# Performance work log

Measured on AMD Instinct MI355X. Metric: run time of the kernel, lower is better.

## Reference

```python
import math
import jax, jax.numpy as jnp
from jax import lax
import numpy as np

D_MODEL = 1024
BATCH = 32
SEQ = 256
DEPTH = 2
DEC_BATCH = 2
DEC_SEQ = 1024
PAST_LEN = 256

GRID_W = 64
MLA_HEADS = 6
MLA_NOPE = 64
MLA_ROPE = 32
MLA_QK = MLA_NOPE + MLA_ROPE
MLA_V = 64
Q_LORA = 256
KV_LORA = 128
NA_HEADS = 6
NA_HD = 64
NA_KR = 8
NA_KW = 16
DF_HEADS = 4
DF_HD = 64
DF_QK = 32

MLA_W = MLA_HEADS * MLA_V
NA_W = NA_HEADS * NA_HD
DF_W = DF_HEADS * DF_HD
MIX_W = MLA_W + NA_W + DF_W
SPLIT_SIZES = (Q_LORA, KV_LORA, MLA_ROPE, NA_W, NA_W, NA_W, DF_W, DF_W, DF_W)
IN_COLS = Q_LORA + KV_LORA + MLA_ROPE + 3 * NA_W + 3 * DF_W
D_FF = -(-8 * D_MODEL // (3 * 256)) * 256
ROPE_BASE = 10000.0
EPS = 1e-6
Q_BLOCK = 128
NEG = -1e30


def _rms(x, g):
    xf = x.astype(jnp.float32)
    y = xf * lax.rsqrt(jnp.mean(xf * xf, axis=-1, keepdims=True) + EPS)
    return (y * g.astype(jnp.float32)).astype(x.dtype)


def _rms_pairs(x, g):
    s = x.shape
    return _rms(x.reshape(s[:-1] + (2, DF_QK)), g).reshape(s)


def _heads(t, n):
    b, l, _ = t.shape
    return t.reshape(b, l, n, -1).transpose(0, 2, 1, 3)


def _merge(t):
    b, h, l, d = t.shape
    return t.transpose(0, 2, 1, 3).reshape(b, l, h * d)


def _axial_rope(length, rot_dim):
    t = jnp.arange(length)
    row = (t // GRID_W).astype(jnp.float32)
    col = (t % GRID_W).astype(jnp.float32)
    n = rot_dim // 4
    inv = 1.0 / (ROPE_BASE ** (jnp.arange(n, dtype=jnp.float32) * 2.0 / (rot_dim // 2)))
    ar = row[:, None] * inv
    ac = col[:, None] * inv
    ang = jnp.concatenate([ar, ar, ac, ac], axis=-1)
    return jnp.cos(ang), jnp.sin(ang)


def _rotate_axial(x):
    xs = x.reshape(x.shape[:-1] + (2, 2, -1))
    x1, x2 = xs[..., 0, :], xs[..., 1, :]
    return jnp.stack([-x2, x1], axis=-2).reshape(x.shape)


def _apply_rope(x, cos, sin):
    xf = x.astype(jnp.float32)
    return (xf * cos + _rotate_axial(xf) * sin).astype(x.dtype)


def _rope_tail(x, cos, sin):
    return jnp.concatenate([x[..., :MLA_NOPE], _apply_rope(x[..., MLA_NOPE:], cos, sin)], axis=-1)


def _rope_pairs(x, cos, sin):
    s = x.shape
    xr = x.reshape(s[:-1] + (2, DF_QK))
    return _apply_rope(xr, cos[:, None], sin[:, None]).reshape(s)


def _over_query_blocks(fn, q):
    b, h, l, d = q.shape
    qb = math.gcd(l, Q_BLOCK)
    nb = l // qb
    blocks = q.reshape(b, h, nb, qb, d).transpose(2, 0, 1, 3, 4)
    out = lax.map(fn, blocks)
    return out.transpose(1, 2, 0, 3, 4).reshape(b, h, l, out.shape[-1])


def _softmax_attend(q, k, v, scale):
    def blk(qb):
        s = jnp.einsum('bhqd,bhkd->bhqk', qb, k).astype(jnp.float32) * scale
        p = jax.nn.softmax(s, axis=-1).astype(v.dtype)
        return jnp.einsum('bhqk,bhkd->bhqd', p, v)
    return _over_query_blocks(blk, q)


def _diff_lambda(lp, lam_init):
    f = lambda a: a.astype(jnp.float32)
    return (jnp.exp(jnp.sum(f(lp['df_lq1']) * f(lp['df_lk1'])))
            - jnp.exp(jnp.sum(f(lp['df_lq2']) * f(lp['df_lk2']))) + lam_init)


def _diff_attend(q, k, v, lp, lam_init):
    scale = DF_QK ** -0.5
    lam = _diff_lambda(lp, lam_init)
    k1, k2 = k[..., :DF_QK], k[..., DF_QK:]

    def blk(qb):
        s1 = jnp.einsum('bhqd,bhkd->bhqk', qb[..., :DF_QK], k1).astype(jnp.float32) * scale
        s2 = jnp.einsum('bhqd,bhkd->bhqk', qb[..., DF_QK:], k2).astype(jnp.float32) * scale
        p = jax.nn.softmax(s1, axis=-1) - lam * jax.nn.softmax(s2, axis=-1)
        return jnp.einsum('bhqk,bhkd->bhqd', p.astype(v.dtype), v)
    o = _over_query_blocks(blk, q)
    return _rms(o, lp['g_df_sub']) * (1.0 - lam_init)


def _neighbourhood_attend(q, k, v, k_ctx, v_ctx, rpb):
    b, h, L, d = q.shape
    rows = L // GRID_W
    kr = min(NA_KR, rows)
    kw = NA_KW
    r = jnp.arange(rows)
    cidx = jnp.arange(GRID_W)
    row_idx = jnp.clip(r - kr // 2, 0, rows - kr)[:, None] + jnp.arange(kr)[None, :]
    col_start = jnp.clip(cidx - kw // 2, 0, GRID_W - kw)
    in_win = (cidx[None, :] >= col_start[:, None]) & (cidx[None, :] < col_start[:, None] + kw)
    rel_r = row_idx - r[:, None] + (NA_KR - 1)
    rel_c = jnp.clip(cidx[None, :] - cidx[:, None], -(kw - 1), kw - 1) + (kw - 1)
    bias = rpb[:, rel_r[:, None, :, None], rel_c[None, :, None, :]]
    qg = q.reshape(b, h, rows, GRID_W, d)
    kg = k.reshape(b, h, rows, GRID_W, d)[:, :, row_idx]
    vg = v.reshape(b, h, rows, GRID_W, d)[:, :, row_idx]
    scale = d ** -0.5
    s_win = jnp.einsum('bhrqd,bhrjkd->bhrqjk', qg, kg).astype(jnp.float32) * scale + bias[None].astype(jnp.float32)
    s_win = jnp.where(in_win[:, None, :], s_win, NEG)
    s_ctx = jnp.einsum('bhrqd,bhcd->bhrqc', qg, k_ctx).astype(jnp.float32) * scale
    n_win = kr * GRID_W
    p = jax.nn.softmax(jnp.concatenate([s_win.reshape(b, h, rows, GRID_W, n_win), s_ctx], axis=-1), axis=-1).astype(v.dtype)
    p_win = p[..., :n_win].reshape(b, h, rows, GRID_W, kr, GRID_W)
    o = (jnp.einsum('bhrqjk,bhrjkd->bhrqd', p_win, vg)
         + jnp.einsum('bhrqc,bhcd->bhrqd', p[..., n_win:], v_ctx))
    return o.reshape(b, h, L, d)


def _modulation(cvec, w_mod, b_mod):
    m = jax.nn.silu(cvec) @ w_mod + b_mod
    return jnp.split(m[:, None, :], 6, axis=-1)


def _split_in(z):
    idx = np.cumsum(SPLIT_SIZES)[:-1].tolist()
    return jnp.split(z, idx, axis=-1)


def _mixer_front(x, mod, lp):
    sh, sc = mod[0], mod[1]
    h = _rms(x, lp['g_mix']) * (1.0 + sc) + sh
    cq, ckv, krope, na_q, na_k, na_v, df_q, df_k, df_v = _split_in(h @ lp['w_in'])
    q_mla = _rms(_heads(_rms(cq, lp['g_qa']) @ lp['w_uq'], MLA_HEADS), lp['g_mla_q'])
    ckv_n = _rms(ckv, lp['g_kva'])
    q_na = _rms(_heads(na_q, NA_HEADS), lp['g_na_q'])
    k_na = _rms(_heads(na_k, NA_HEADS), lp['g_na_k'])
    v_na = _heads(na_v, NA_HEADS)
    q_df = _rms_pairs(_heads(df_q, DF_HEADS), lp['g_df_q'])
    k_df = _rms_pairs(_heads(df_k, DF_HEADS), lp['g_df_k'])
    v_df = _heads(df_v, DF_HEADS)
    return q_mla, ckv_n, krope, q_na, k_na, v_na, q_df, k_df, v_df


def _mla_keys(ckv_n, krope, lp):
    kv = _heads(ckv_n @ lp['w_ukv'], MLA_HEADS)
    b, h, l, _ = kv.shape
    kr = jnp.broadcast_to(krope[:, None], (b, h, l, MLA_ROPE))
    k = _rms(jnp.concatenate([kv[..., :MLA_NOPE], kr], axis=-1), lp['g_mla_k'])
    return k, kv[..., MLA_NOPE:]


def _finish(x, o_mla, o_na, o_df, mod, lp):
    mix = jnp.concatenate([_merge(o_mla), _merge(o_na), _merge(o_df)], axis=-1) @ lp['w_out']
    x = x + mod[2] * mix
    h = _rms(x, lp['g_ffn']) * (1.0 + mod[4]) + mod[3]
    ffn = (jax.nn.silu(h @ lp['w_gate']) * (h @ lp['w_up'])) @ lp['w_down']
    return x + mod[5] * ffn


def _context_layer(x, mod, lp, lam_init):
    q_mla, ckv_n, krope, q_na, k_na, v_na, q_df, k_df, v_df = _mixer_front(x, mod, lp)
    k_mla, v_mla = _mla_keys(ckv_n, krope, lp)
    o_mla = _softmax_attend(q_mla, k_mla, v_mla, MLA_QK ** -0.5)
    o_na = _softmax_attend(q_na, k_na, v_na, NA_HD ** -0.5)
    o_df = _diff_attend(q_df, k_df, v_df, lp, lam_init)
    return _finish(x, o_mla, o_na, o_df, mod, lp), (ckv_n, krope, k_na, v_na, k_df, v_df)


def _latent_layer(x, mod, lp, lam_init, ctx):
    ckv_c, krope_c, k_na_c, v_na_c, k_df_c, v_df_c = ctx
    L = x.shape[1]
    cos_m, sin_m = _axial_rope(L, MLA_ROPE)
    cos_d, sin_d = _axial_rope(L, DF_QK)
    q_mla, ckv_n, krope, q_na, k_na, v_na, q_df, k_df, v_df = _mixer_front(x, mod, lp)
    q_mla = _rope_tail(q_mla, cos_m, sin_m)
    k_lat, v_lat = _mla_keys(ckv_n, krope, lp)
    k_lat = _rope_tail(k_lat, cos_m, sin_m)
    k_ctx, v_ctx = _mla_keys(ckv_c, krope_c, lp)
    o_mla = _softmax_attend(q_mla, jnp.concatenate([k_ctx, k_lat], axis=2),
                            jnp.concatenate([v_ctx, v_lat], axis=2), MLA_QK ** -0.5)
    o_na = _neighbourhood_attend(q_na, k_na, v_na, k_na_c, v_na_c, lp['na_rpb'])
    q_df = _rope_pairs(q_df, cos_d, sin_d)
    k_df = _rope_pairs(k_df, cos_d, sin_d)
    o_df = _diff_attend(q_df, jnp.concatenate([k_df_c, k_df], axis=2),
                        jnp.concatenate([v_df_c, v_df], axis=2), lp, lam_init)
    return _finish(x, o_mla, o_na, o_df, mod, lp)


def setup_inputs(seed: int = 0) -> dict:
    key = jax.random.key(seed)
    ks = jax.random.split(key, 36)
    f32 = jnp.float32
    nrm = lambda k, shape, s: jax.random.normal(k, shape, f32) * s
    gain = lambda k, shape: 1.0 + 0.05 * jax.random.normal(k, shape, f32)
    return {
        'x_prompt': nrm(ks[0], (BATCH, SEQ, D_MODEL), 1.0),
        'x_sample': nrm(ks[1], (DEC_BATCH, DEC_SEQ, D_MODEL), 1.0),
        'cache_mla_ckv': nrm(ks[2], (DEC_BATCH, DEPTH, PAST_LEN, KV_LORA), 1.0),
        'cache_mla_krope': nrm(ks[3], (DEC_BATCH, DEPTH, PAST_LEN, MLA_ROPE), 1.0),
        'cache_na_k': nrm(ks[4], (DEC_BATCH, DEPTH, NA_HEADS, PAST_LEN, NA_HD), 1.0),
        'cache_na_v': nrm(ks[5], (DEC_BATCH, DEPTH, NA_HEADS, PAST_LEN, NA_HD), 1.0),
        'cache_df_k': nrm(ks[6], (DEC_BATCH, DEPTH, DF_HEADS, PAST_LEN, 2 * DF_QK), 1.0),
        'cache_df_v': nrm(ks[7], (DEC_BATCH, DEPTH, DF_HEADS, PAST_LEN, DF_HD), 1.0),
        'c': nrm(ks[8], (DEC_BATCH, D_MODEL), 1.0),
        'c_ctx': nrm(ks[9], (D_MODEL,), 1.0),
        'w_mod': nrm(ks[10], (DEPTH, D_MODEL, 6 * D_MODEL), 0.5 * D_MODEL ** -0.5),
        'b_mod': nrm(ks[11], (DEPTH, 6 * D_MODEL), 0.01),
        'g_mix': gain(ks[12], (DEPTH, D_MODEL)),
        'w_in': nrm(ks[13], (DEPTH, D_MODEL, IN_COLS), D_MODEL ** -0.5),
        'g_qa': gain(ks[14], (DEPTH, Q_LORA)),
        'w_uq': nrm(ks[15], (DEPTH, Q_LORA, MLA_HEADS * MLA_QK), Q_LORA ** -0.5),
        'g_kva': gain(ks[16], (DEPTH, KV_LORA)),
        'w_ukv': nrm(ks[17], (DEPTH, KV_LORA, MLA_HEADS * (MLA_NOPE + MLA_V)), KV_LORA ** -0.5),
# ... rest of the reference not shown
```

## Files before the change

### kernel.hip

```cpp
#include <hip/hip_runtime.h>
#include <hip/hip_cooperative_groups.h>
#include <cstdio>
#include <cstdint>
namespace cg = cooperative_groups;

typedef unsigned short u16;
typedef __attribute__((ext_vector_type(8))) short bf16x8;
typedef __attribute__((ext_vector_type(4))) float f32x4;
typedef __attribute__((ext_vector_type(16))) float f32x16;
typedef __attribute__((ext_vector_type(4))) unsigned u32x4;

#define DI __device__ __forceinline__

constexpr int D = 1024;
constexpr int TCTX = 8192;
constexpr int TLAT = 2048;
constexpr int T = TCTX + TLAT;
constexpr int NIN = 2560;
constexpr int DFF = 2816;
constexpr int NGU = 2 * DFF;
constexpr float EPS = 1e-6f;
constexpr int NKL = 1280;

constexpr size_t OUT_YP = 0;
// ... 691 lines not shown
            v[bj][0] = acc[ai][bj][m][0] * rstd * g0;
            v[bj][1] = acc[ai][bj][m][1] * rstd * g1;
          }
          if (!is_ctx) {
            const float pos = ra ? (float)(s & 63) : (float)(s >> 6);
#pragma unroll
            for (int bj = 0; bj < 2; ++bj)
#pragma unroll
              for (int n = 0; n < 2; ++n)
#pragma unroll
                for (int e = 0; e < 4; ++e) {
                  const int i = 4 * n + e;
                  const float inv = (i == 0) ? 1.0f : (i == 1) ? 0.31622776601683794f : (i == 2) ? 0.1f : (i == 3) ? 0.031622776601683794f
                                  : (i == 4) ? 0.01f : (i == 5) ? 0.0031622776601683794f : (i == 6) ? 0.001f : 0.00031622776601683794f;
                  const float ang = pos * inv;
                  const float cs = __cosf(ang), sn = __sinf(ang);
                  const float x = v[bj][n][e];
                  const float partner = __shfl_xor(x, 16);
                  v[bj][n][e] = x * cs + (half ? partner : -partner) * sn;
                }
          }
          if (isq) {
            u16* qp = p.qdf + (size_t)t * 256 + hd * 64 + c8;
            st_bf8(qp, v[0][0], v[0][1]); st_bf8(qp + 32, v[1][0], v[1][1]);
          } else if (is_ctx) {
            float* op = p.out + OUT_DFK + ((size_t)((b * 2 + l) * 4 + hd) * 256 + s) * 64 + c8;
            st_nt4(op, v[0][0]); st_nt4(op + 4, v[0][1]); st_nt4(op + 32, v[1][0]); st_nt4(op + 36, v[1][1]);
            u16* kp = p.kdf_c + (size_t)(b * 4 + hd) * (256 * 64);
            st_bf8(kp + kf_off(s, c8, 4), v[0][0], v[0][1]); st_bf8(kp + kf_off(s, 32 + c8, 4), v[1][0], v[1][1]);
          } else {
            u16* kp = p.kdf_l + (size_t)l * (2 * 4 * NKL * 64) + (size_t)(b * 4 + hd) * (NKL * 64);
            st_bf8(kp + kf_off(256 + s, c8, 4), v[0][0], v[0][1]); st_bf8(kp + kf_off(256 + s, 32 + c8, 4), v[1][0], v[1][1]);
          }
        }
    } else {
#pragma unroll
      for (int ai = 0; ai < 2; ++ai)
#pragma unroll
        for (int m = 0; m < 4; ++m) {
          asm volatile("" ::: "memory");
          const int t = r0 + ai * 128 + m * 16, s = s0 + ai * 128 + m * 16;
          float* kp = p.krope + (size_t)t * 32 + c8;
          *(f32x4*)(kp) = acc[ai][0][m][0]; *(f32x4*)(kp + 4) = acc[ai][0][m][1];
          if (is_ctx) {
            float* op = p.out + OUT_KROPE + ((size_t)(b * 2 + l) * 256 + s) * 32 + c8;
            st_nt4(op, acc[ai][0][m][0]); st_nt4(op + 4, acc[ai][0][m][1]);
          }
        }
    }
  }
};

template <int WHICH  >
struct EpiRes {
  const Params& p; int l;
  DI void operator()(const AccT& acc, const pg8::Unit& u, int wr, int wc, int fr, int fq) const {
    const int cond = u.pm < 32 ? 0 : 1 + ((u.pm - 32) >> 2);
    const int c0 = u.pn * 256 + wc * 64 + 8 * fq;
    const float* gate = p.mod + (size_t)((l * 3 + cond) * 6 + (WHICH == 0 ? 2 : 5)) * D + c0;
    f32x4 gv[2][2];
#pragma unroll
    for (int bj = 0; bj < 2; ++bj)
#pragma unroll
      for (int n = 0; n < 2; ++n) gv[bj][n] = *(const f32x4*)(gate + bj * 32 + 4 * n);
    u16* dsth = (WHICH == 0) ? p.xa : p.xb;
    const bool to_out = (WHICH == 1 && l == 1);
#pragma unroll
    for (int ai = 0; ai < 2; ++ai)
#pragma unroll
      for (int mh = 0; mh < 2; ++mh) {
        f32x4 xi[2][2][2];
#pragma unroll
        for (int mm = 0; mm < 2; ++mm) {
          const int m = mh * 2 + mm;
          const int t = u.pm * 256 + ai * 128 + wr * 64 + m * 16 + fr;
          const ResSrc xin = (WHICH == 0) ? xrow_in(p, l, t) : xa_row(p, t);
#pragma unroll
          for (int bj = 0; bj < 2; ++bj)
#pragma unroll
            for (int n = 0; n < 2; ++n) xi[mm][bj][n] = res_ld4(xin, c0 + bj * 32 + 4 * n);
        }
#pragma unroll
        for (int mm = 0; mm < 2; ++mm) {
          const int m = mh * 2 + mm;
          const int t = u.pm * 256 + ai * 128 + wr * 64 + m * 16 + fr;
          if (to_out) {
            float* xo = p.out + (size_t)t * D + c0;
#pragma unroll
            for (int bj = 0; bj < 2; ++bj)
#pragma unroll
              for (int n = 0; n < 2; ++n) st_nt4(xo + bj * 32 + 4 * n, xi[mm][bj][n] + gv[bj][n] * acc[ai][bj][m][n]);
          } else {
            u16* xo = dsth + (size_t)t * D + c0;
#pragma unroll
            for (int bj = 0; bj < 2; ++bj)
              st_bf8(xo + bj * 32, xi[mm][bj][0] + gv[bj][0] * acc[ai][bj][m][0], xi[mm][bj][1] + gv[bj][1] * acc[ai][bj][m][1]);
          }
        }
      }
  }
};

struct EpiGU {
  const Params& p;
  DI void operator()(const AccT& acc, const pg8::Unit& u, int wr, int wc, int fr, int fq) const {
    const int f0 = u.pn * 128 + wc * 32 + 8 * fq;
#pragma unroll
    for (int ai = 0; ai < 2; ++ai)
#pragma unroll
      for (int m = 0; m < 4; ++m) {
        const int t = u.pm * 256 + ai * 128 + wr * 64 + m * 16 + fr;
        f32x4 o[2];
#pragma unroll
        for (int n = 0; n < 2; ++n)
#pragma unroll
          for (int e = 0; e < 4; ++e) {
            const float gvv = acc[ai][0][m][n][e], uv = acc[ai][1][m][n][e];
            o[n][e] = gvv / (1.f + __expf(-gvv)) * uv;
          }
        st_bf8(p.act + (size_t)t * DFF + f0, o[0], o[1]);
      }
  }
};

DI void mla_q_load(const Params& p, int l, int tb, bf16x8 (&bfr)[16], float& rstd) {
  const int lane = TIDX & 63, l31 = lane & 31, hh = lane >> 5;
  const int tok = tb * 32 + l31;
  const float* cqrow = p.cq + (size_t)tok * 256;
  const float* gq = p.g_qa + l * 256;
  float ss = 0.f;
#pragma unroll
  for (int ks = 0; ks < 16; ++ks) {
    const int k = ks * 16 + 8 * hh;
    const float4 a = *(const float4*)(cqrow + k), b2 = *(const float4*)(cqrow + k + 4);
    const float4 ga = *(const float4*)(gq + k), gb = *(const float4*)(gq + k + 4);
    ss += a.x * a.x + a.y * a.y + a.z * a.z + a.w * a.w + b2.x * b2.x + b2.y * b2.y + b2.z * b2.z + b2.w * b2.w;
    bfr[ks] = pack8(a.x * ga.x, a.y * ga.y, a.z * ga.z, a.w * ga.w, b2.x * gb.x, b2.y * gb.y, b2.z * gb.z, b2.w * gb.w);
  }
  ss += __shfl_xor(ss, 32);
  rstd = rsqrtf(ss * (1.f / 256.f) + EPS);
}

DI void mla_q_compute(const Params& p, int l, int tb, int h, const LAS unsigned char* wl, const bf16x8 (&bfr)[16], float rstd) {
  const int lane = TIDX & 63, l31 = lane & 31, hh = lane >> 5;
  const int tok = tb * 32 + l31;
  float4 gq2[3][4];
#pragma unroll
  for (int nt = 0; nt < 3; ++nt)
#pragma unroll
    for (int gi = 0; gi < 4; ++gi) gq2[nt][gi] = *(const float4*)(p.g_mla_q + l * 96 + nt * 32 + 8 * gi + 4 * hh);
  f32x16 acc[3];
  const LAS unsigned char* W = wl + lane * 16;
#pragma unroll
  for (int nt = 0; nt < 3; ++nt) {
#pragma unroll
    for (int r = 0; r < 16; ++r) acc[nt][r] = 0.f;
#pragma unroll
    for (int ks = 0; ks < 16; ++ks) {
      const bf16x8 wf = *(const LAS bf16x8*)(W + (nt * 16 + ks) * 1024);
      acc[nt] = mfma32(wf, bfr[ks], acc[nt]);
    }
  }
  float s2 = 0.f;
#pragma unroll
  for (int nt = 0; nt < 3; ++nt)
#pragma unroll
    for (int r = 0; r < 16; ++r) { acc[nt][r] *= rstd; s2 += acc[nt][r] * acc[nt][r]; }
  s2 += __shfl_xor(s2, 32);
  const float rstd2 = rsqrtf(s2 * (1.f / 96.f) + EPS) * 0.14724444602590306f;
#pragma unroll
  for (int nt = 0; nt < 3; ++nt)
#pragma unroll
    for (int gi = 0; gi < 4; ++gi) {
      const float4 gg = gq2[nt][gi];
      acc[nt][4 * gi + 0] *= rstd2 * gg.x; acc[nt][4 * gi + 1] *= rstd2 * gg.y;
      acc[nt][4 * gi + 2] *= rstd2 * gg.z; acc[nt][4 * gi + 3] *= rstd2 * gg.w;
    }
  if (tok >= TCTX) rope32(acc[2], (tok - TCTX) & 1023, hh);
  u16* qo = p.qmla + (size_t)tok * 576 + h * 96 + 4 * hh;
#pragma unroll
  for (int nt = 0; nt < 3; ++nt)
#pragma unroll
    for (int gi = 0; gi < 4; ++gi)
      st_bf4(qo + nt * 32 + 8 * gi, acc[nt][4 * gi], acc[nt][4 * gi + 1], acc[nt][4 * gi + 2], acc[nt][4 * gi + 3]);
}

struct KvRow { const float* csrc; const float* krsrc; int b, s; bool is_tok, is_ctx; };
DI KvRow kv_row(const Params& p, int l, int rb) {
  const int lane = TIDX & 63, l31 = lane & 31;
  const int row = rb * 32 + l31;
  KvRow r;
  r.is_tok = row < T;
  r.is_ctx = row < TCTX;
  if (r.is_tok) {
    r.csrc = p.ckv + (size_t)row * 128;
    r.krsrc = p.krope + (size_t)row * 32;
    if (r.is_ctx) { r.b = row >> 8; r.s = row & 255; }
    else { r.b = (row - TCTX) >> 10; r.s = (row - TCTX) & 1023; }
  } else {
    const int rr = row - T;
    r.b = rr >> 8; r.s = rr & 255;
    r.csrc = p.cache_mla_ckv + ((size_t)(r.b * 2 + l) * 256 + r.s) * 128;
    r.krsrc = p.cache_mla_krope + ((size_t)(r.b * 2 + l) * 256 + r.s) * 32;
  }
  return r;
}

DI void mla_kv_load(const Params& p, int l, int rb, bf16x8 (&bfr)[8], float& rstd) {
  const int lane = TIDX & 63, hh = lane >> 5;
  const KvRow R = kv_row(p, l, rb);
  const float* gk = p.g_kva + l * 128;
  float ss = 0.f;
#pragma unroll
  for (int ks = 0; ks < 8; ++ks) {
    const int k = ks * 16 + 8 * hh;
    const float4 a = *(const float4*)(R.csrc + k), b2 = *(const float4*)(R.csrc + k + 4);
    float4 ga = make_float4(1.f, 1.f, 1.f, 1.f), gb = ga;
    if (R.is_tok) { ga = *(const float4*)(gk + k); gb = *(const float4*)(gk + k + 4); }
    ss += a.x * a.x + a.y * a.y + a.z * a.z + a.w * a.w + b2.x * b2.x + b2.y * b2.y + b2.z * b2.z + b2.w * b2.w;
    bfr[ks] = pack8(a.x * ga.x, a.y * ga.y, a.z * ga.z, a.w * ga.w, b2.x * gb.x, b2.y * gb.y, b2.z * gb.z, b2.w * gb.w);
  }
  ss += __shfl_xor(ss, 32);
  rstd = R.is_tok ? rsqrtf(ss * (1.f / 128.f) + EPS) : 1.f;
}

DI void mla_kv_compute(const Params& p, int l, int rb, int h, const LAS unsigned char* wl, const bf16x8 (&bfr)[8], float rstd) {
  const int lane = TIDX & 63, hh = lane >> 5;
  const KvRow R = kv_row(p, l, rb);
  const bool is_tok = R.is_tok, is_ctx = R.is_ctx;
  const int b = R.b, s = R.s;
  const float* gk = p.g_kva + l * 128;
  f32x16 kr;
#pragma unroll
  for (int gi = 0; gi < 4; ++gi) {
    const float4 v = *(const float4*)(R.krsrc + 8 * gi + 4 * hh);
    kr[4 * gi] = v.x; kr[4 * gi + 1] = v.y; kr[4 * gi + 2] = v.z; kr[4 * gi + 3] = v.w;
  }
  const float* g = p.g_mla_k + l * 96;
  float4 gk0[4], gk1[4], gk2[4];
#pragma unroll
  for (int gi = 0; gi < 4; ++gi) {
    gk0[gi] = *(const float4*)(g + 8 * gi + 4 * hh); gk1[gi] = *(const float4*)(g + 32 + 8 * gi + 4 * hh); gk2[gi] = *(const float4*)(g + 64 + 8 * gi + 4 * hh);
  }
  f32x16 acc[4];
  const LAS unsigned char* W = wl + lane * 16;
#pragma unroll
  for (int nt = 0; nt < 4; ++nt) {
#pragma unroll
    for (int r = 0; r < 16; ++r) acc[nt][r] = 0.f;
#pragma unroll
    for (int ks = 0; ks < 8; ++ks) {
      const bf16x8 wf = *(const LAS bf16x8*)(W + (nt * 8 + ks) * 1024);
      acc[nt] = mfma32(wf, bfr[ks], acc[nt]);
    }
  }
  float sk = 0.f;
#pragma unroll
  for (int nt = 0; nt < 4; ++nt)
#pragma unroll
    for (int r = 0; r < 16; ++r) acc[nt][r] *= rstd;
#pragma unroll
  for (int r = 0; r < 16; ++r) sk += acc[0][r] * acc[0][r] + acc[1][r] * acc[1][r] + kr[r] * kr[r];
  sk += __shfl_xor(sk, 32);
  const float rstdk = rsqrtf(sk * (1.f / 96.f) + EPS);
#pragma unroll
  for (int gi = 0; gi < 4; ++gi) {
    const float4 g0 = gk0[gi], g1 = gk1[gi], g2 = gk2[gi];
    acc[0][4 * gi] *= rstdk * g0.x; acc[0][4 * gi + 1] *= rstdk * g0.y; acc[0][4 * gi + 2] *= rstdk * g0.z; acc[0][4 * gi + 3] *= rstdk * g0.w;
    acc[1][4 * gi] *= rstdk * g1.x; acc[1][4 * gi + 1] *= rstdk * g1.y; acc[1][4 * gi + 2] *= rstdk * g1.z; acc[1][4 * gi + 3] *= rstdk * g1.w;
    kr[4 * gi] *= rstdk * g2.x; kr[4 * gi + 1] *= rstdk * g2.y; kr[4 * gi + 2] *= rstdk * g2.z; kr[4 * gi + 3] *= rstdk * g2.w;
  }
  if (is_tok && !is_ctx) rope32(kr, s, hh);
  u16 *kd, *vd;
  int kidx;
  if (is_ctx) {
    kidx = s;
    kd = p.kmla_c + (size_t)(b * 6 + h) * (256 * 96);
    vd = p.vmla_c + (size_t)(b * 6 + h) * (64 * 256);
  } else {
    kidx = is_tok ? 256 + s : s;
    kd = p.kmla_l + (size_t)l * (2 * 6 * NKL * 96) + (size_t)(b * 6 + h) * (NKL * 96);
    vd = p.vmla_l + (size_t)l * (2 * 6 * 64 * NKL) + (size_t)(b * 6 + h) * (64 * NKL);
  }
#pragma unroll
  for (int gi = 0; gi < 4; ++gi) {
    st_bf4(kd + kf_off(kidx, 8 * gi, 6) + 4 * hh, acc[0][4 * gi], acc[0][4 * gi + 1], acc[0][4 * gi + 2], acc[0][4 * gi + 3]);
    st_bf4(kd + kf_off(kidx, 32 + 8 * gi, 6) + 4 * hh, acc[1][4 * gi], acc[1][4 * gi + 1], acc[1][4 * gi + 2], acc[1][4 * gi + 3]);
    st_bf4(kd + kf_off(kidx, 64 + 8 * gi, 6) + 4 * hh, kr[4 * gi], kr[4 * gi + 1], kr[4 * gi + 2], kr[4 * gi + 3]);
  }
#pragma unroll
  for (int nt = 0; nt < 2; ++nt)
#pragma unroll
    for (int r = 0; r < 16; ++r) {
      const int d = nt * 32 + (r & 3) + 8 * (r >> 2) + 4 * hh;
      vd[vf_off(kidx, d)] = f2bf(acc[2 + nt][r]);
    }
  if (is_ctx && h == 0) {
    float* ob = p.out + OUT_CKV + ((size_t)(b * 2 + l) * 256 + s) * 128;
    float4 oa[8], obv[8];
#pragma unroll
    for (int ks = 0; ks < 8; ++ks) {
      const int k = ks * 16 + 8 * hh;
      const float4 a = *(const float4*)(R.csrc + k), b2 = *(const float4*)(R.csrc + k + 4);
      const float4 ga = *(const float4*)(gk + k), gb = *(const float4*)(gk + k + 4);
      oa[ks] = make_float4(a.x * rstd * ga.x, a.y * rstd * ga.y, a.z * rstd * ga.z, a.w * rstd * ga.w);
      obv[ks] = make_float4(b2.x * rstd * gb.x, b2.y * rstd * gb.y, b2.z * rstd * gb.z, b2.w * rstd * gb.w);
    }
#pragma unroll
    for (int ks = 0; ks < 8; ++ks) {
      const int k = ks * 16 + 8 * hh;
      st_nt4(ob + k, (f32x4){oa[ks].x, oa[ks].y, oa[ks].z, oa[ks].w});
      st_nt4(ob + k + 4, (f32x4){obv[ks].x, obv[ks].y, obv[ks].z, obv[ks].w});
    }
  }
}

DI void phase_mla_up(const Params& p, int l, char* lds) {
  const int tid = TIDX, lane = tid & 63, w = __builtin_amdgcn_readfirstlane(tid >> 6);
  LAS unsigned char* ldsl = (LAS unsigned char*)lds;
  const int nslot = ((int)gridDim.x + 7) >> 3;
  for (int it0 = (BIDX & 7) * nslot + (BIDX >> 3); it0 < 252 + 8 * nslot; it0 += 8 * nslot) {
    const int item = it0;
    if (item >= 252 || (BIDX >> 3) >= nslot) break;
    __syncthreads();
    const bool hasq = item < 240;
    const int h = item % 6, grp = item / 6;
    if (hasq) {
      const u16* wsrc = p.wuq_t + (size_t)l * 576 * 256 + (size_t)(h * 3) * (16 * 512) + lane * 8;
#pragma unroll
      for (int i = 0; i < 6; ++i) {
        const int blk = w + 8 * i;
        __builtin_amdgcn_global_load_lds((const unsigned*)(wsrc + blk * 512), (LAS unsigned*)(ldsl + blk * 1024), 16, 0, 0);
      }
    }
    {
      const u16* wsrc = p.wukv_t + (size_t)l * 768 * 128 + (size_t)(h * 4) * (8 * 512) + lane * 8;
#pragma unroll
      for (int i = 0; i < 4; ++i) {
        const int blk = w + 8 * i;
        __builtin_amdgcn_global_load_lds((const unsigned*)(wsrc + blk * 512), (LAS unsigned*)(ldsl + 49152 + blk * 1024), 16, 0, 0);
      }
    }
    bf16x8 bq[16], bk[8];
    float rq = 1.f, rk = 1.f;
    if (hasq) mla_q_load(p, l, grp * 8 + w, bq, rq);
    mla_kv_load(p, l, grp * 8 + w, bk, rk);
    asm volatile("s_waitcnt vmcnt(0)" ::: "memory");
    __syncthreads();
    if (hasq) mla_q_compute(p, l, grp * 8 + w, h, ldsl, bq, rq);
    mla_kv_compute(p, l, grp * 8 + w, h, ldsl + 49152, bk, rk);
  }
}

constexpr int ATT_NST = 8, ATT_STB = 10240, ATT_RPB_OFF = ATT_NST * ATT_STB;
#define ATT_BAR() do { __builtin_amdgcn_s_barrier(); asm volatile("" ::: "memory"); } while (0)

template <int NDK>
DI void att_issue(LAS unsigned char* lds, const u16* Kb, const u16* Vb, int kt, int st, int w, int lane) {
#pragma unroll
  for (int i = 0; i < 2; ++i) {
    const int j = w + 8 * i;
    if (j < NDK + 4) {
      const u16* src = (j < NDK) ? Kb + (size_t)kt * (NDK * 512) + j * 512 : Vb + (size_t)kt * 2048 + (j - NDK) * 512;
      const int dst = st * ATT_STB + ((j < NDK) ? j * 1024 : 6144 + (j - NDK) * 1024);
      __builtin_amdgcn_global_load_lds((const unsigned*)(src + lane * 8), (LAS unsigned*)(lds + dst), 16, 0, 0);
    }
  }
}

template <int DQK, int MODE>
DI void attn_block_single(LAS unsigned char* lds, const u16* __restrict__ Kb, const u16* __restrict__ Vb, const u16* __restrict__ qrow,
                          u16* __restrict__ orow, float scale, int ntiles, int r, int qc, int rs0) {
  const int tid = TIDX, lane = tid & 63, w = __builtin_amdgcn_readfirstlane(tid >> 6), hh = lane >> 5;
  constexpr int NDK = DQK / 16;
  const int nl = (w + 8 < NDK + 4) ? 2 : 1;
#define ATT_KT(t_) ((MODE == 1 && (t_) >= 8) ? 8 + (rs0 + (((t_) - 8) >> 1)) * 2 + (((t_) - 8) & 1) : (t_))
  for (int tt = 0; tt < ATT_NST - 1; ++tt) { const int tc = min(tt, ntiles - 1); att_issue<NDK>(lds, Kb, Vb, ATT_KT(tc), tt, w, lane); }
  bf16x8 qf[NDK];
#pragma unroll
  for (int dk = 0; dk < NDK; ++dk) qf[dk] = *(const bf16x8*)(qrow + dk * 16 + 8 * hh);
#pragma unroll
  for (int dk = 0; dk < NDK; ++dk) asm volatile("" :: "v"(qf[dk]));
  f32x16 o0, o1;
#pragma unroll
  for (int i = 0; i < 16; ++i) { o0[i] = 0.f; o1[i] = 0.f; }
  float mrun = -1e30f, lsum = 0.f;
  int rs = 0, cs = 0;
  if (MODE == 1) { rs = min(max(r - 4, 0), 8); cs = min(max(qc - 8, 0), 48); }
  const LAS float* rpbl = (const LAS float*)(lds + ATT_RPB_OFF);
  for (int t = 0; t < ntiles; ++t) {
    if (nl == 2) asm volatile("s_waitcnt vmcnt(12)" ::: "memory"); else asm volatile("s_waitcnt vmcnt(6)" ::: "memory");
    ATT_BAR();
    { const int tn = min(t + ATT_NST - 1, ntiles - 1); att_issue<NDK>(lds, Kb, Vb, ATT_KT(tn), (t + ATT_NST - 1) & (ATT_NST - 1), w, lane); }
    int jr = 0, ct = 0;
    if (MODE == 1 && t >= 8) {
      jr = rs0 + ((t - 8) >> 1) - rs; ct = (t - 8) & 1;
      if (jr < 0 || jr > 7) continue;
    }
    const LAS unsigned char* sp = lds + (t & (ATT_NST - 1)) * ATT_STB + lane * 16;
    f32x16 s;
#pragma unroll
    for (int i = 0; i < 16; ++i) s[i] = 0.f;
    __builtin_amdgcn_s_setprio(1);
#pragma unroll
    for (int dk = 0; dk < NDK; ++dk) s = mfma32(*(const LAS bf16x8*)(sp + dk * 1024), qf[dk], s);
    __builtin_amdgcn_s_setprio(0);
    const bf16x8 v00 = *(const LAS bf16x8*)(sp + 6144), v01 = *(const LAS bf16x8*)(sp + 6144 + 1024),
                 v10 = *(const LAS bf16x8*)(sp + 6144 + 2048), v11 = *(const LAS bf16x8*)(sp + 6144 + 3072);
    float tmax = -1e30f;
    if (MODE == 1 && t >= 8) {
      const LAS float* rp = rpbl + (rs + jr - r + 7) * 31;
#pragma unroll
      for (int reg = 0; reg < 16; ++reg) {
        const int kc = ct * 32 + (reg & 3) + 8 * (reg >> 2) + 4 * hh;
        const int rc = min(max(kc - qc, -15), 15) + 15;
        const float bias = rp[rc];
        const float v = (kc >= cs && kc < cs + 16) ? s[reg] + bias : -1e30f;
        s[reg] = v;
        tmax = fmaxf(tmax, v);
      }
    } else {
#pragma unroll
      for (int reg = 0; reg < 16; ++reg) tmax = fmaxf(tmax, s[reg]);
    }
    tmax = fmaxf(tmax, __shfl_xor(tmax, 32));
    const float mn = fmaxf(mrun, tmax);
    if (__builtin_amdgcn_ballot_w64(mn != mrun) != 0ull) {
      const float alpha = __builtin_amdgcn_exp2f(mrun - mn);
      lsum *= alpha;
#pragma unroll
      for (int i = 0; i < 16; ++i) { o0[i] *= alpha; o1[i] *= alpha; }
    }
    mrun = mn;
    float ps = 0.f;
#pragma unroll
    for (int reg = 0; reg < 16; ++reg) { const float pv = __builtin_amdgcn_exp2f(s[reg] - mn); s[reg] = pv; ps += pv; }
    lsum += ps;
    const bf16x8 pf0 = pack8(s[0], s[1], s[2], s[3], s[4], s[5], s[6], s[7]);
    const bf16x8 pf1 = pack8(s[8], s[9], s[10], s[11], s[12], s[13], s[14], s[15]);
    __builtin_amdgcn_s_setprio(1);
    o0 = mfma32(v00, pf0, o0);
    o1 = mfma32(v01, pf0, o1);
    o0 = mfma32(v10, pf1, o0);
    o1 = mfma32(v11, pf1, o1);
    __builtin_amdgcn_s_setprio(0);
  }
#undef ATT_KT
  asm volatile("s_waitcnt vmcnt(0)" ::: "memory");
  ATT_BAR();
  lsum += __shfl_xor(lsum, 32);
  const float inv = 1.f / lsum;
  u16* op = orow + 4 * hh;
#pragma unroll
  for (int gi = 0; gi < 4; ++gi) {
    st_bf4(op + 8 * gi, o0[4 * gi] * inv, o0[4 * gi + 1] * inv, o0[4 * gi + 2] * inv, o0[4 * gi + 3] * inv);
    st_bf4(op + 32 + 8 * gi, o1[4 * gi] * inv, o1[4 * gi + 1] * inv, o1[4 * gi + 2] * inv, o1[4 * gi + 3] * inv);
  }
}

template <int DQK>
DI void attn_block_pp(LAS unsigned char* lds, const u16* __restrict__ Kb, const u16* __restrict__ Vb, const u16* __restrict__ qrow,
                      u16* __restrict__ orow, int ntiles) {
  const int tid = TIDX, lane = tid & 63, w = __builtin_amdgcn_readfirstlane(tid >> 6), hh = lane >> 5;
  constexpr int NDK = DQK / 16;
  const int nl = (w + 8 < NDK + 4) ? 2 : 1;
  for (int tt = 0; tt < ATT_NST - 1; ++tt) att_issue<NDK>(lds, Kb, Vb, min(tt, ntiles - 1), tt, w, lane);
  bf16x8 qf[NDK];
#pragma unroll
  for (int dk = 0; dk < NDK; ++dk) qf[dk] = *(const bf16x8*)(qrow + dk * 16 + 8 * hh);
#pragma unroll
  for (int dk = 0; dk < NDK; ++dk) asm volatile("" :: "v"(qf[dk]));
  f32x16 o0, o1;
#pragma unroll
  for (int i = 0; i < 16; ++i) { o0[i] = 0.f; o1[i] = 0.f; }
  float mrun = -1e30f, lsum = 0.f;
  asm volatile("s_waitcnt vmcnt(0)" ::: "memory");
  ATT_BAR();
  f32x16 sn;
#pragma unroll
  for (int i = 0; i < 16; ++i) sn[i] = 0.f;
  {
    const LAS unsigned char* sp0 = lds + lane * 16;
#pragma unroll
    for (int dk = 0; dk < NDK; ++dk) sn = mfma32(*(const LAS bf16x8*)(sp0 + dk * 1024), qf[dk], sn);
  }
  for (int t = 0; t < ntiles; ++t) {
    if (nl == 2) asm volatile("s_waitcnt vmcnt(10)" ::: "memory"); else asm volatile("s_waitcnt vmcnt(5)" ::: "memory");
    ATT_BAR();
    { const int tn = min(t + ATT_NST - 1, ntiles - 1); att_issue<NDK>(lds, Kb, Vb, tn, (t + ATT_NST - 1) & (ATT_NST - 1), w, lane); }
    const LAS unsigned char* sp = lds + (t & (ATT_NST - 1)) * ATT_STB + lane * 16;
    const LAS unsigned char* spn = lds + ((t + 1) & (ATT_NST - 1)) * ATT_STB + lane * 16;
    f32x16 s = sn;
    const bf16x8 v00 = *(const LAS bf16x8*)(sp + 6144), v01 = *(const LAS bf16x8*)(sp + 6144 + 1024),
                 v10 = *(const LAS bf16x8*)(sp + 6144 + 2048), v11 = *(const LAS bf16x8*)(sp + 6144 + 3072);
#pragma unroll
    for (int i = 0; i < 16; ++i) sn[i] = 0.f;
#pragma unroll
    for (int dk = 0; dk < NDK; ++dk) sn = mfma32(*(const LAS bf16x8*)(spn + dk * 1024), qf[dk], sn);
    float tmax = -1e30f;
#pragma unroll
    for (int reg = 0; reg < 16; ++reg) tmax = fmaxf(tmax, s[reg]);
    tmax = fmaxf(tmax, __shfl_xor(tmax, 32));
    const float mn = fmaxf(mrun, tmax);
    {
      const float alpha = __builtin_amdgcn_exp2f(mrun - mn);
      lsum *= alpha;
#pragma unroll
      for (int i = 0; i < 16; ++i) { o0[i] *= alpha; o1[i] *= alpha; }
    }
    mrun = mn;
    float ps = 0.f;
#pragma unroll
    for (int reg = 0; reg < 16; ++reg) { const float pv = __builtin_amdgcn_exp2f(s[reg] - mn); s[reg] = pv; ps += pv; }
    lsum += ps;
    const bf16x8 pf0 = pack8(s[0], s[1], s[2], s[3], s[4], s[5], s[6], s[7]);
    const bf16x8 pf1 = pack8(s[8], s[9], s[10], s[11], s[12], s[13], s[14], s[15]);
    __builtin_amdgcn_s_setprio(1);
    o0 = mfma32(v00, pf0, o0);
    o1 = mfma32(v01, pf0, o1);
    o0 = mfma32(v10, pf1, o0);
    o1 = mfma32(v11, pf1, o1);
    __builtin_amdgcn_s_setprio(0);
  }
  asm volatile("s_waitcnt vmcnt(0)" ::: "memory");
  ATT_BAR();
  lsum += __shfl_xor(lsum, 32);
  const float inv = 1.f / lsum;
  u16* op = orow + 4 * hh;
#pragma unroll
  for (int gi = 0; gi < 4; ++gi) {
    st_bf4(op + 8 * gi, o0[4 * gi] * inv, o0[4 * gi + 1] * inv, o0[4 * gi + 2] * inv, o0[4 * gi + 3] * inv);
    st_bf4(op + 32 + 8 * gi, o1[4 * gi] * inv, o1[4 * gi + 1] * inv, o1[4 * gi + 2] * inv, o1[4 * gi + 3] * inv);
  }
}

DI void attn_block_diff(LAS unsigned char* lds, const u16* __restrict__ Kb, const u16* __restrict__ Vb, const u16* __restrict__ qrow,
                        u16* __restrict__ orow, float scale, int ntiles, float lam, const float* __restrict__ gsub, float outscale) {
  const int tid = TIDX, lane = tid & 63, w = __builtin_amdgcn_readfirstlane(tid >> 6), hh = lane >> 5;
  for (int tt = 0; tt < ATT_NST - 1; ++tt) att_issue<4>(lds, Kb, Vb, min(tt, ntiles - 1), tt, w, lane);
  bf16x8 qf[4];
#pragma unroll
  for (int dk = 0; dk < 4; ++dk) qf[dk] = *(const bf16x8*)(qrow + dk * 16 + 8 * hh);
#pragma unroll
  for (int dk = 0; dk < 4; ++dk) asm volatile("" :: "v"(qf[dk]));
  f32x16 oa0, oa1, ob0, ob1;
#pragma unroll
  for (int i = 0; i < 16; ++i) { oa0[i] = 0.f; oa1[i] = 0.f; ob0[i] = 0.f; ob1[i] = 0.f; }
  float m1 = -1e30f, l1 = 0.f, m2 = -1e30f, l2 = 0.f;
  asm volatile("s_waitcnt vmcnt(0)" ::: "memory");
  ATT_BAR();
  f32x16 sn1, sn2;
#pragma unroll
  for (int i = 0; i < 16; ++i) { sn1[i] = 0.f; sn2[i] = 0.f; }
  {
    const LAS unsigned char* sp0 = lds + lane * 16;
    sn1 = mfma32(*(const LAS bf16x8*)(sp0), qf[0], sn1); sn2 = mfma32(*(const LAS bf16x8*)(sp0 + 2048), qf[2], sn2);
    sn1 = mfma32(*(const LAS bf16x8*)(sp0 + 1024), qf[1], sn1); sn2 = mfma32(*(const LAS bf16x8*)(sp0 + 3072), qf[3], sn2);
  }
  for (int t = 0; t < ntiles; ++t) {
    asm volatile("s_waitcnt vmcnt(5)" ::: "memory");
    ATT_BAR();
    att_issue<4>(lds, Kb, Vb, min(t + ATT_NST - 1, ntiles - 1), (t + ATT_NST - 1) & (ATT_NST - 1), w, lane);
    const LAS unsigned char* sp = lds + (t & (ATT_NST - 1)) * ATT_STB + lane * 16;
    const LAS unsigned char* spn = lds + ((t + 1) & (ATT_NST - 1)) * ATT_STB + lane * 16;
    f32x16 s1 = sn1, s2 = sn2;
#pragma unroll
    for (int i = 0; i < 16; ++i) { sn1[i] = 0.f; sn2[i] = 0.f; }
    sn1 = mfma32(*(const LAS bf16x8*)(spn), qf[0], sn1); sn2 = mfma32(*(const LAS bf16x8*)(spn + 2048), qf[2], sn2);
    sn1 = mfma32(*(const LAS bf16x8*)(spn + 1024), qf[1], sn1); sn2 = mfma32(*(const LAS bf16x8*)(spn + 3072), qf[3], sn2);
    const bf16x8 v00 = *(const LAS bf16x8*)(sp + 6144), v10 = *(const LAS bf16x8*)(sp + 6144 + 1024),
                 v01 = *(const LAS bf16x8*)(sp + 6144 + 2048), v11 = *(const LAS bf16x8*)(sp + 6144 + 3072);
    float t1 = -1e30f, t2 = -1e30f;
#pragma unroll
    for (int reg = 0; reg < 16; ++reg) {
      t1 = fmaxf(t1, s1[reg]); t2 = fmaxf(t2, s2[reg]);
    }
    t1 = fmaxf(t1, __shfl_xor(t1, 32));
    t2 = fmaxf(t2, __shfl_xor(t2, 32));
    const float mn1 = fmaxf(m1, t1), mn2 = fmaxf(m2, t2);
    {
      const float a1 = __builtin_amdgcn_exp2f(m1 - mn1), a2 = __builtin_amdgcn_exp2f(m2 - mn2);
      l1 *= a1; l2 *= a2;
#pragma unroll
      for (int i = 0; i < 16; ++i) { oa0[i] *= a1; oa1[i] *= a1; ob0[i] *= a2; ob1[i] *= a2; }
    }
    m1 = mn1; m2 = mn2;
    float p1 = 0.f, p2 = 0.f;
#pragma unroll
    for (int reg = 0; reg < 16; ++reg) {
      const float e1 = __builtin_amdgcn_exp2f(s1[reg] - mn1), e2 = __builtin_amdgcn_exp2f(s2[reg] - mn2);
      s1[reg] = e1; s2[reg] = e2; p1 += e1; p2 += e2;
    }
    l1 += p1; l2 += p2;
    const bf16x8 pa0 = pack8(s1[0], s1[1], s1[2], s1[3], s1[4], s1[5], s1[6], s1[7]);
    const bf16x8 pa1 = pack8(s1[8], s1[9], s1[10], s1[11], s1[12], s1[13], s1[14], s1[15]);
    const bf16x8 pb0 = pack8(s2[0], s2[1], s2[2], s2[3], s2[4], s2[5], s2[6], s2[7]);
    const bf16x8 pb1 = pack8(s2[8], s2[9], s2[10], s2[11], s2[12], s2[13], s2[14], s2[15]);
    __builtin_amdgcn_s_setprio(1);
    oa0 = mfma32(v00, pa0, oa0); oa1 = mfma32(v10, pa0, oa1);
    oa0 = mfma32(v01, pa1, oa0); oa1 = mfma32(v11, pa1, oa1);
    ob0 = mfma32(v00, pb0, ob0); ob1 = mfma32(v10, pb0, ob1);
    ob0 = mfma32(v01, pb1, ob0); ob1 = mfma32(v11, pb1, ob1);
    __builtin_amdgcn_s_setprio(0);
  }
  asm volatile("s_waitcnt vmcnt(0)" ::: "memory");
  ATT_BAR();
  l1 += __shfl_xor(l1, 32);
  l2 += __shfl_xor(l2, 32);
  const float i1 = 1.f / l1, i2 = lam / l2;
  float ss = 0.f;
#pragma unroll
  for (int i = 0; i < 16; ++i) {
    oa0[i] = oa0[i] * i1 - ob0[i] * i2;
    oa1[i] = oa1[i] * i1 - ob1[i] * i2;
    ss += oa0[i] * oa0[i] + oa1[i] * oa1[i];
  }
  ss += __shfl_xor(ss, 32);
  const float rstd = rsqrtf(ss * (1.f / 64.f) + EPS) * outscale;
  u16* op = orow + 4 * hh;
  float4 gs0[4], gs1[4];
#pragma unroll
  for (int gi = 0; gi < 4; ++gi) { gs0[gi] = *(const float4*)(gsub + 8 * gi + 4 * hh); gs1[gi] = *(const float4*)(gsub + 32 + 8 * gi + 4 * hh); }
#pragma unroll
  for (int gi = 0; gi < 4; ++gi) {
    const float4 g0 = gs0[gi], g1 = gs1[gi];
    st_bf4(op + 8 * gi, oa0[4 * gi] * rstd * g0.x, oa0[4 * gi + 1] * rstd * g0.y, oa0[4 * gi + 2] * rstd * g0.z, oa0[4 * gi + 3] * rstd * g0.w);
    st_bf4(op + 32 + 8 * gi, oa1[4 * gi] * rstd * g1.x, oa1[4 * gi + 1] * rstd * g1.y, oa1[4 * gi + 2] * rstd * g1.z, oa1[4 * gi + 3] * rstd * g1.w);
  }
}

constexpr int ATT_ITEMS = 640;
DI void phase_attn(const Params& p, int l, char* ldsg) {
  LAS unsigned char* lds = (LAS unsigned char*)ldsg;
  const int tid = TIDX, lane = tid & 63, l31 = lane & 31, w = __builtin_amdgcn_readfirstlane(tid >> 6);
  const float lam = p.lam[l];
  const float outscale = 1.f - lam_init_of(l);
  volatile LAS unsigned* slot = (volatile LAS unsigned*)(lds + 131072 + 8);
  for (;;) {
    __syncthreads();
    if (tid == 0) *slot = atomicAdd(&p.counters[l], 1u);
    __syncthreads();
    const unsigned it = __builtin_amdgcn_readfirstlane(*slot);
    if (it >= (unsigned)ATT_ITEMS) break;
    int idx = (int)it;
    if (idx < 32) {
      const int b = idx >> 4, h = (idx >> 2) & 3, qb = (idx & 3) * 8 + w;
      const int tok = TCTX + b * 1024 + qb * 32 + l31;
      attn_block_diff(lds, p.kdf_l + (size_t)l * (2 * 4 * NKL * 64) + (size_t)(b * 4 + h) * (NKL * 64),
                      p.vdf_l + (size_t)l * (2 * 4 * 64 * NKL) + (size_t)(b * 4 + h) * (64 * NKL), p.qdf + (size_t)tok * 256 + h * 64,
                      p.o + (size_t)tok * D + 768 + h * 64, 0.17677669529663687f, 40, lam, p.g_df_sub + l * 64, outscale);
      continue;
    }
    idx -= 32;
    if (idx < 48) {
      const int b = idx / 24, h = (idx >> 2) % 6, qb = (idx & 3) * 8 + w;
      const int tok = TCTX + b * 1024 + qb * 32 + l31;
      attn_block_pp<96>(lds, p.kmla_l + (size_t)l * (2 * 6 * NKL * 96) + (size_t)(b * 6 + h) * (NKL * 96),
                               p.vmla_l + (size_t)l * (2 * 6 * 64 * NKL) + (size_t)(b * 6 + h) * (64 * NKL), p.qmla + (size_t)tok * 576 + h * 96,
                               p.o + (size_t)tok * D + h * 64, 40);
      continue;
    }
    idx -= 48;
    if (idx < 48) {
      const int b = idx / 24, h = (idx >> 2) % 6, qt = idx & 3, qb = qt * 8 + w;
      const int tok = TCTX + b * 1024 + qb * 32 + l31;
      {
        const float* rg = p.na_rpb + (size_t)(l * 6 + h) * (15 * 31);
        LAS float* rl = (LAS float*)(lds + ATT_RPB_OFF);
        if (tid < 465) rl[tid] = rg[tid] * 1.4426950408889634f;
      }
      const int r0 = qt * 4;
      const int rs0 = min(max(r0 - 4, 0), 8), rs3 = min(max(r0 + 3 - 4, 0), 8);
      const int ntiles = 8 + 2 * (rs3 + 8 - rs0);
      attn_block_single<64, 1>(lds, p.kna_l + (size_t)l * (2 * 6 * NKL * 64) + (size_t)(b * 6 + h) * (NKL * 64),
                               p.vna_l + (size_t)l * (2 * 6 * 64 * NKL) + (size_t)(b * 6 + h) * (64 * NKL), p.qna + (size_t)tok * 384 + h * 64,
                               p.o + (size_t)tok * D + 384 + h * 64, 0.125f, ntiles, qb >> 1, (qb & 1) * 32 + l31, rs0);
      continue;
    }
    idx -= 48;
    if (idx < 192) {
      const int b = idx / 6, h = idx % 6;
      const int tok = b * 256 + w * 32 + l31;
      attn_block_pp<96>(lds, p.kmla_c + (size_t)(b * 6 + h) * (256 * 96), p.vmla_c + (size_t)(b * 6 + h) * (64 * 256),
                               p.qmla + (size_t)tok * 576 + h * 96, p.o + (size_t)tok * D + h * 64, 8);
      continue;
    }
    idx -= 192;
    if (idx < 192) {
      const int b = idx / 6, h = idx % 6;
      const int tok = b * 256 + w * 32 + l31;
      attn_block_pp<64>(lds, p.kna_c + (size_t)(b * 6 + h) * (256 * 64), p.vna_c + (size_t)(b * 6 + h) * (64 * 256),
                               p.qna + (size_t)tok * 384 + h * 64, p.o + (size_t)tok * D + 384 + h * 64, 8);
      continue;
    }
    idx -= 192;
    {
      const int b = idx >> 2, h = idx & 3;
      const int tok = b * 256 + w * 32 + l31;
      attn_block_diff(lds, p.kdf_c + (size_t)(b * 4 + h) * (256 * 64), p.vdf_c + (size_t)(b * 4 + h) * (64 * 256), p.qdf + (size_t)tok * 256 + h * 64,
                      p.o + (size_t)tok * D + 768 + h * 64, 0.17677669529663687f, 8, lam, p.g_df_sub + l * 64, outscale);
    }
  }
}

__global__ void __launch_bounds__(512, 2) fwd_megakernel(Params p, int ph_begin, int ph_end) {
  __shared__ __attribute__((aligned(16))) char lds[131072 + 16];
  cg::grid_group grid = cg::this_grid();
  if (ph_begin < 0) grid.sync();
  if (threadIdx.x == 0) *(uint4*)(lds + 131072) = make_uint4(0u, 0u, 0u, 0u);
  __syncthreads();
  XcdBarrier xb = xcd_barrier_post(p.bar, (volatile LAS unsigned*)(lds + 131072));
  LAS unsigned char* ldsl = (LAS unsigned char*)lds;
  for (int ph = ph_begin; ph < ph_end; ++ph) {
    if (ph > ph_begin) xcd_barrier(xb);
    if (ph == 0) { phase_prep(p, lds); continue; }
    const int l = (ph - 1) >> 3, s = (ph - 1) & 7;
    switch (s) {
      case 0: if (l == 1) prep_deferred(p, lds, 1 << 20); phase_norm(p, l, 0); break;
      case 1: { EpiIn e{p, l}; pg8::gemm_phase(ldsl, p.h, p.win_t + (size_t)l * NIN * D, T, NIN, D, e); } break;
      case 2: phase_mla_up(p, l, lds); break;
      case 3: phase_attn(p, l, lds); break;
      case 4: { EpiRes<0> e{p, l}; pg8::gemm_phase(ldsl, p.o, p.wout_t + (size_t)l * D * D, T, D, D, e); if (l == 0) prep_deferred(p, lds, BIDX >= 160 ? 4 : 0); } break;
      case 5: phase_norm(p, l, 1); break;
      case 6: { EpiGU e{p}; pg8::gemm_phase(ldsl, p.h, p.wgu_t + (size_t)l * NGU * D, T, NGU, D, e); } break;
      case 7: { EpiRes<1> e{p, l}; pg8::gemm_phase(ldsl, p.act, p.wdn_t + (size_t)l * D * DFF, T, D, DFF, e); if (l == 0) prep_deferred(p, lds, 1 << 20); } break;
    }
  }
}

extern "C" void kernel_launch(void* const* d_in, const int* in_sizes, int n_in, void* d_out, int out_size, void* d_ws, size_t ws_size,
                              hipStream_t stream) {
  static int grid_blocks = 0;
  if (!grid_blocks) {
    int dev = 0, cus = 0, per_cu = 0;
    hipGetDevice(&dev);
    hipDeviceGetAttribute(&cus, hipDeviceAttributeMultiprocessorCount, dev);
    hipOccupancyMaxActiveBlocksPerMultiprocessor(&per_cu, fwd_megakernel, 512, 0);
// ... 52 lines not shown
```

Before: 976.5 us.

## Interleave projection MFMAs, drop QK prefetch, skip unchanged-max rescale in diff attention

The MLA q and k projection loops are reordered so that each k-step issues independent MFMAs into all output tiles, rather than finishing one tile before starting the next. This removes serial dependence between MFMAs. In the differential attention block, the software-pipelined next-tile QK MFMAs are removed. QK is now computed from the current tile at raised priority, with the vmcnt wait adjusted to match. The online-softmax rescale of each accumulator pair is skipped when no lane's running max changed, which saves VALU multiplies but adds a ballot and branch per tile and gives up QK/softmax overlap.

```diff
diff --git a/kernel.hip b/kernel.hip
--- a/kernel.hip
+++ b/kernel.hip
@@ -867,14 +867,16 @@
   f32x16 acc[3];
   const LAS unsigned char* W = wl + lane * 16;
 #pragma unroll
-  for (int nt = 0; nt < 3; ++nt) {
+  for (int nt = 0; nt < 3; ++nt)
 #pragma unroll
     for (int r = 0; r < 16; ++r) acc[nt][r] = 0.f;
 #pragma unroll
-    for (int ks = 0; ks < 16; ++ks) {
-      const bf16x8 wf = *(const LAS bf16x8*)(W + (nt * 16 + ks) * 1024);
-      acc[nt] = mfma32(wf, bfr[ks], acc[nt]);
-    }
+  for (int ks = 0; ks < 16; ++ks) {
+    const bf16x8 w0 = *(const LAS bf16x8*)(W + (0 * 16 + ks) * 1024), w1 = *(const LAS bf16x8*)(W + (1 * 16 + ks) * 1024),
+                 w2 = *(const LAS bf16x8*)(W + (2 * 16 + ks) * 1024);
+    acc[0] = mfma32(w0, bfr[ks], acc[0]);
+    acc[1] = mfma32(w1, bfr[ks], acc[1]);
+    acc[2] = mfma32(w2, bfr[ks], acc[2]);
   }
   float s2 = 0.f;
 #pragma unroll
@@ -960,14 +962,17 @@
   f32x16 acc[4];
   const LAS unsigned char* W = wl + lane * 16;
 #pragma unroll
-  for (int nt = 0; nt < 4; ++nt) {
+  for (int nt = 0; nt < 4; ++nt)
 #pragma unroll
     for (int r = 0; r < 16; ++r) acc[nt][r] = 0.f;
 #pragma unroll
-    for (int ks = 0; ks < 8; ++ks) {
-      const bf16x8 wf = *(const LAS bf16x8*)(W + (nt * 8 + ks) * 1024);
-      acc[nt] = mfma32(wf, bfr[ks], acc[nt]);
-    }
+  for (int ks = 0; ks < 8; ++ks) {
+    const bf16x8 w0 = *(const LAS bf16x8*)(W + (0 * 8 + ks) * 1024), w1 = *(const LAS bf16x8*)(W + (1 * 8 + ks) * 1024),
+                 w2 = *(const LAS bf16x8*)(W + (2 * 8 + ks) * 1024), w3 = *(const LAS bf16x8*)(W + (3 * 8 + ks) * 1024);
+    acc[0] = mfma32(w0, bfr[ks], acc[0]);
+    acc[1] = mfma32(w1, bfr[ks], acc[1]);
+    acc[2] = mfma32(w2, bfr[ks], acc[2]);
+    acc[3] = mfma32(w3, bfr[ks], acc[3]);
   }
   float sk = 0.f;
 #pragma unroll
@@ -1262,27 +1267,18 @@
 #pragma unroll
   for (int i = 0; i < 16; ++i) { oa0[i] = 0.f; oa1[i] = 0.f; ob0[i] = 0.f; ob1[i] = 0.f; }
   float m1 = -1e30f, l1 = 0.f, m2 = -1e30f, l2 = 0.f;
-  asm volatile("s_waitcnt vmcnt(0)" ::: "memory");
-  ATT_BAR();
-  f32x16 sn1, sn2;
-#pragma unroll
-  for (int i = 0; i < 16; ++i) { sn1[i] = 0.f; sn2[i] = 0.f; }
-  {
-    const LAS unsigned char* sp0 = lds + lane * 16;
-    sn1 = mfma32(*(const LAS bf16x8*)(sp0), qf[0], sn1); sn2 = mfma32(*(const LAS bf16x8*)(sp0 + 2048), qf[2], sn2);
-    sn1 = mfma32(*(const LAS bf16x8*)(sp0 + 1024), qf[1], sn1); sn2 = mfma32(*(const LAS bf16x8*)(sp0 + 3072), qf[3], sn2);
-  }
   for (int t = 0; t < ntiles; ++t) {
-    asm volatile("s_waitcnt vmcnt(5)" ::: "memory");
+    asm volatile("s_waitcnt vmcnt(6)" ::: "memory");
     ATT_BAR();
     att_issue<4>(lds, Kb, Vb, min(t + ATT_NST - 1, ntiles - 1), (t + ATT_NST - 1) & (ATT_NST - 1), w, lane);
     const LAS unsigned char* sp = lds + (t & (ATT_NST - 1)) * ATT_STB + lane * 16;
-    const LAS unsigned char* spn = lds + ((t + 1) & (ATT_NST - 1)) * ATT_STB + lane * 16;
-    f32x16 s1 = sn1, s2 = sn2;
-#pragma unroll
-    for (int i = 0; i < 16; ++i) { sn1[i] = 0.f; sn2[i] = 0.f; }
-    sn1 = mfma32(*(const LAS bf16x8*)(spn), qf[0], sn1); sn2 = mfma32(*(const LAS bf16x8*)(spn + 2048), qf[2], sn2);
-    sn1 = mfma32(*(const LAS bf16x8*)(spn + 1024), qf[1], sn1); sn2 = mfma32(*(const LAS bf16x8*)(spn + 3072), qf[3], sn2);
+    f32x16 s1, s2;
+#pragma unroll
+    for (int i = 0; i < 16; ++i) { s1[i] = 0.f; s2[i] = 0.f; }
+    __builtin_amdgcn_s_setprio(1);
+    s1 = mfma32(*(const LAS bf16x8*)(sp), qf[0], s1); s1 = mfma32(*(const LAS bf16x8*)(sp + 1024), qf[1], s1);
+    s2 = mfma32(*(const LAS bf16x8*)(sp + 2048), qf[2], s2); s2 = mfma32(*(const LAS bf16x8*)(sp + 3072), qf[3], s2);
+    __builtin_amdgcn_s_setprio(0);
     const bf16x8 v00 = *(const LAS bf16x8*)(sp + 6144), v10 = *(const LAS bf16x8*)(sp + 6144 + 1024),
                  v01 = *(const LAS bf16x8*)(sp + 6144 + 2048), v11 = *(const LAS bf16x8*)(sp + 6144 + 3072);
     float t1 = -1e30f, t2 = -1e30f;
@@ -1293,11 +1289,17 @@
     t1 = fmaxf(t1, __shfl_xor(t1, 32));
     t2 = fmaxf(t2, __shfl_xor(t2, 32));
     const float mn1 = fmaxf(m1, t1), mn2 = fmaxf(m2, t2);
-    {
-      const float a1 = __builtin_amdgcn_exp2f(m1 - mn1), a2 = __builtin_amdgcn_exp2f(m2 - mn2);
-      l1 *= a1; l2 *= a2;
-#pragma unroll
-      for (int i = 0; i < 16; ++i) { oa0[i] *= a1; oa1[i] *= a1; ob0[i] *= a2; ob1[i] *= a2; }
+    if (__builtin_amdgcn_ballot_w64(mn1 != m1) != 0ull) {
+      const float a1 = __builtin_amdgcn_exp2f(m1 - mn1);
+      l1 *= a1;
+#pragma unroll
+      for (int i = 0; i < 16; ++i) { oa0[i] *= a1; oa1[i] *= a1; }
+    }
+    if (__builtin_amdgcn_ballot_w64(mn2 != m2) != 0ull) {
+      const float a2 = __builtin_amdgcn_exp2f(m2 - mn2);
+      l2 *= a2;
+#pragma unroll
+      for (int i = 0; i < 16; ++i) { ob0[i] *= a2; ob1[i] *= a2; }
     }
     m1 = mn1; m2 = mn2;
     float p1 = 0.f, p2 = 0.f;
```

Result: no change. 974.2 us (-0.2%).
